# Optimization experiments

Measured on AMD Instinct MI355X. Metric: run time of the kernel, lower is better.

## Reference

```python
"""One inference step (2 interleaved layers) of a chunk-causal hybrid streaming encoder.

Layer i uses token mixer (i mod 2): layer 0 = stick-breaking attention (no positional
encoding, strictly causal per frame), layer 1 = differential attention with ALiBi and a
block-causal chunk mask (CHUNK = 64). Every layer: pre-RMSNorm -> token mixer -> residual,
pre-RMSNorm -> squared-ReLU MLP (4*D) -> residual. One final RMSNorm.

Inputs:
  x_prompt (BATCH, SEQ, D_MODEL)          first SEQ frames of BATCH new streams (positions 0..SEQ-1)
  x_sample (DEC_BATCH, DEC_SEQ, D_MODEL)  next DEC_SEQ frames of DEC_BATCH running streams
                                          (positions PAST_LEN..PAST_LEN+DEC_SEQ-1)
  cache_k, cache_v (DEPTH, DEC_BATCH, PAST_LEN, D_MODEL)  per-layer K / V rows of the PAST_LEN cached
                                          frames, head-partitioned by that layer's mixer
  weights: norm_attn (DEPTH,D), w_qkv (DEPTH,D,3D), w_o (DEPTH,D,D), lambda_q1/k1/q2/k2
           (DEPTH//2, DIFF_QK_DIM), subln_g (DEPTH//2, DIFF_V_DIM), norm_mlp (DEPTH,D),
           w_up (DEPTH,D,4D), w_down (DEPTH,4D,D), norm_final (D,)
Returns the tuple
  (y_prompt    (BATCH, SEQ, D_MODEL),
   y_sample    (DEC_BATCH, DEC_SEQ, D_MODEL),
   new_k_prompt (DEPTH, BATCH, SEQ, D_MODEL),  new_v_prompt (DEPTH, BATCH, SEQ, D_MODEL),
   new_k_sample (DEPTH, DEC_BATCH, DEC_SEQ, D_MODEL), new_v_sample (DEPTH, DEC_BATCH, DEC_SEQ, D_MODEL))
"""
import math
import jax, jax.numpy as jnp
from jax import lax
import numpy as np

D_MODEL = 2048
BATCH = 4
SEQ = 8192
DEPTH = 2
DEC_BATCH = 8
DEC_SEQ = 16
PAST_LEN = 2048

CHUNK = 64
Q_BLOCK = 128
N_MIXERS = 2
SB_HEADS = 16
SB_HEAD_DIM = D_MODEL // SB_HEADS
DIFF_HEADS = 8
DIFF_QK_DIM = D_MODEL // (2 * DIFF_HEADS)
DIFF_V_DIM = 2 * DIFF_QK_DIM
D_FF = 4 * D_MODEL
N_DIFF_LAYERS = DEPTH // N_MIXERS
NORM_EPS = 1e-6
SUBLN_EPS = 1e-5


def rmsnorm(x, g, eps=NORM_EPS):
    xf = x.astype(jnp.float32)
    y = xf * lax.rsqrt(jnp.mean(xf * xf, axis=-1, keepdims=True) + eps)
    return (y * g.astype(jnp.float32)).astype(x.dtype)


def alibi_slopes(n):
    return jnp.asarray(np.array([2.0 ** (-8.0 * (i + 1) / n) for i in range(n)], dtype=np.float32))


def diff_lambda_init(layer_idx):
    return 0.8 - 0.6 * math.exp(-0.3 * layer_idx)


def stick_breaking_attn(q, k, v, q_pos, k_pos):
    z = jnp.einsum("bqhd,bkhd->bhqk", q.astype(jnp.float32), k.astype(jnp.float32)) * (SB_HEAD_DIM ** -0.5)
    allowed = k_pos[None, :] < q_pos[:, None]
    log_fail = jnp.where(allowed, jax.nn.log_sigmoid(-z), 0.0)
    suffix = lax.cumsum(log_fail, axis=3, reverse=True) - log_fail
    w = jnp.where(allowed, jnp.exp(jax.nn.log_sigmoid(z) + suffix), 0.0)
    out = jnp.einsum("bhqk,bkhd->bqhd", w, v.astype(jnp.float32))
    return out.astype(q.dtype)


def diff_attn(q, k, v, q_pos, k_pos, lam, subln_g, lambda_init):
    B, Tq = q.shape[:2]
    Tk = k.shape[1]
    s = jnp.einsum("bqhd,bkhd->bhqk", q.astype(jnp.float32), k.astype(jnp.float32)) * (DIFF_QK_DIM ** -0.5)
    slopes = jnp.repeat(alibi_slopes(DIFF_HEADS), 2)
    dist = jnp.abs(q_pos[:, None] - k_pos[None, :]).astype(jnp.float32)
    allowed = (k_pos[None, :] // CHUNK) <= (q_pos[:, None] // CHUNK)
    s = jnp.where(allowed, s - slopes[:, None, None] * dist, -jnp.inf)
    p = jax.nn.softmax(s, axis=-1).reshape(B, DIFF_HEADS, 2, Tq, Tk)
    w = p[:, :, 0] - lam * p[:, :, 1]
    o = jnp.einsum("bhqk,bkhd->bqhd", w, v.astype(jnp.float32))
    o = rmsnorm(o, subln_g, SUBLN_EPS) * (1.0 - lambda_init)
    return o.astype(q.dtype)


def sweep_query_blocks(attn_fn, q, q_pos):
    B, T = q.shape[:2]
    if T <= Q_BLOCK:
        return attn_fn(q, q_pos)
    nb = T // Q_BLOCK
    qb = jnp.moveaxis(q.reshape(B, nb, Q_BLOCK, *q.shape[2:]), 1, 0)
    pb = q_pos.reshape(nb, Q_BLOCK)
    ob = lax.map(lambda a: attn_fn(a[0], a[1]), (qb, pb))
    ob = jnp.moveaxis(ob, 0, 1)
    return ob.reshape(B, T, *ob.shape[3:])


def trunk_layer(i, x, past_k, past_v, q_pos, k_pos, g_attn, w_qkv_i, w_o_i,
                lq1, lk1, lq2, lk2, subln_g, g_mlp, w_up_i, w_down_i):
    B, T, _ = x.shape
    h = rmsnorm(x, g_attn)
    q, k, v = jnp.split(h @ w_qkv_i, 3, axis=-1)
    k_all = k if past_k is None else jnp.concatenate([past_k.astype(k.dtype), k], axis=1)
    v_all = v if past_v is None else jnp.concatenate([past_v.astype(v.dtype), v], axis=1)
    Tk = k_all.shape[1]
    if i % N_MIXERS == 0:
        qh = q.reshape(B, T, SB_HEADS, SB_HEAD_DIM)
        kh = k_all.reshape(B, Tk, SB_HEADS, SB_HEAD_DIM)
        vh = v_all.reshape(B, Tk, SB_HEADS, SB_HEAD_DIM)
        fn = lambda qb, pb: stick_breaking_attn(qb, kh, vh, pb, k_pos)
    else:
        j = i // N_MIXERS
        lam = (jnp.exp(jnp.sum(lq1[j].astype(jnp.float32) * lk1[j].astype(jnp.float32)))
               - jnp.exp(jnp.sum(lq2[j].astype(jnp.float32) * lk2[j].astype(jnp.float32)))
               + diff_lambda_init(i))
        qh = q.reshape(B, T, 2 * DIFF_HEADS, DIFF_QK_DIM)
        kh = k_all.reshape(B, Tk, 2 * DIFF_HEADS, DIFF_QK_DIM)
        vh = v_all.reshape(B, Tk, DIFF_HEADS, DIFF_V_DIM)
        g_sub = subln_g[j]
        li = diff_lambda_init(i)
        fn = lambda qb, pb: diff_attn(qb, kh, vh, pb, k_pos, lam, g_sub, li)
    mix = sweep_query_blocks(fn, qh, q_pos).reshape(B, T, D_MODEL)
    x = x + mix @ w_o_i
    h2 = rmsnorm(x, g_mlp)
    x = x + jnp.square(jax.nn.relu(h2 @ w_up_i)) @ w_down_i
    return x, k, v


def setup_inputs(seed: int = 0) -> dict:
    key = jax.random.key(seed)
    ks = jax.random.split(key, 16)
    f32 = jnp.float32
    nd = max(N_DIFF_LAYERS, 1) if DEPTH > 1 else N_DIFF_LAYERS
    return {
        "x_prompt": jax.random.normal(ks[0], (BATCH, SEQ, D_MODEL), f32),
        "x_sample": jax.random.normal(ks[1], (DEC_BATCH, DEC_SEQ, D_MODEL), f32),
        "cache_k": jax.random.normal(ks[2], (DEPTH, DEC_BATCH, PAST_LEN, D_MODEL), f32),
        "cache_v": jax.random.normal(ks[3], (DEPTH, DEC_BATCH, PAST_LEN, D_MODEL), f32),
        "norm_attn": 1.0 + 0.01 * jax.random.normal(ks[4], (DEPTH, D_MODEL), f32),
        "w_qkv": jax.random.normal(ks[5], (DEPTH, D_MODEL, 3 * D_MODEL), f32) * D_MODEL ** -0.5,
        "w_o": jax.random.normal(ks[6], (DEPTH, D_MODEL, D_MODEL), f32) * D_MODEL ** -0.5,
        "lambda_q1": 0.1 * jax.random.normal(ks[7], (nd, DIFF_QK_DIM), f32),
        "lambda_k1": 0.1 * jax.random.normal(ks[8], (nd, DIFF_QK_DIM), f32),
        "lambda_q2": 0.1 * jax.random.normal(ks[9], (nd, DIFF_QK_DIM), f32),
        "lambda_k2": 0.1 * jax.random.normal(ks[10], (nd, DIFF_QK_DIM), f32),
        "subln_g": 1.0 + 0.01 * jax.random.normal(ks[11], (nd, DIFF_V_DIM), f32),
        "norm_mlp": 1.0 + 0.01 * jax.random.normal(ks[12], (DEPTH, D_MODEL), f32),
        "w_up": jax.random.normal(ks[13], (DEPTH, D_MODEL, D_FF), f32) * D_MODEL ** -0.5,
        "w_down": jax.random.normal(ks[14], (DEPTH, D_FF, D_MODEL), f32) * D_FF ** -0.5,
        "norm_final": 1.0 + 0.01 * jax.random.normal(ks[15], (D_MODEL,), f32),
    }


def reference(x_prompt, x_sample, cache_k, cache_v, norm_attn, w_qkv, w_o,
              lambda_q1, lambda_k1, lambda_q2, lambda_k2, subln_g,
              norm_mlp, w_up, w_down, norm_final):
    t_p = x_prompt.shape[1]
    t_s = x_sample.shape[1]
    past = cache_k.shape[2]
    pos_p = jnp.arange(t_p, dtype=jnp.int32)
    pos_s = past + jnp.arange(t_s, dtype=jnp.int32)
    pos_s_keys = jnp.arange(past + t_s, dtype=jnp.int32)
    xp, xs = x_prompt, x_sample
    kp, vp, ksm, vsm = [], [], [], []
    for i in range(DEPTH):
        shared = (norm_attn[i], w_qkv[i], w_o[i], lambda_q1, lambda_k1, lambda_q2, lambda_k2,
                  subln_g, norm_mlp[i], w_up[i], w_down[i])
        xp, k_new, v_new = trunk_layer(i, xp, None, None, pos_p, pos_p, *shared)
        xs, k_s, v_s = trunk_layer(i, xs, cache_k[i], cache_v[i], pos_s, pos_s_keys, *shared)
        kp.append(k_new); vp.append(v_new); ksm.append(k_s); vsm.append(v_s)
    y_prompt = rmsnorm(xp, norm_final)
    y_sample = rmsnorm(xs, norm_final)
    return (y_prompt, y_sample, jnp.stack(kp), jnp.stack(vp), jnp.stack(ksm), jnp.stack(vsm))
```

## Files before the change

kernel.hip:

```cpp
#include <hip/hip_runtime.h>
#include <cstdio>
#include <cstdint>
constexpr int D = 2048, BATCH = 4, SEQ = 8192, DEC_B = 8, DEC_T = 16, PAST = 2048, FF = 8192;
constexpr int MP = BATCH * SEQ;
constexpr int MS = DEC_B * DEC_T;
constexpr int MV = MP + MS;
constexpr int M = 33024;
constexpr size_t QKV_WS_Q = (size_t)451 << 20, QKV_WS_STRIDE = (size_t)129 << 20;
constexpr size_t QKV_OUT_KP = (size_t)MV * D, QKV_OUT_VP = QKV_OUT_KP + 2 * (size_t)MP * D, QKV_OUT_KS = QKV_OUT_VP + 2 * (size_t)MP * D, QKV_OUT_VS = QKV_OUT_KS + 2 * (size_t)MS * D;
namespace pg8 {
#define PG8_LAS __attribute__((address_space(3)))
typedef unsigned short bf16_t;
typedef short bf16x8 __attribute__((ext_vector_type(8)));
typedef float f32x4 __attribute__((ext_vector_type(4)));
typedef unsigned u32x4 __attribute__((ext_vector_type(4)));
constexpr int BM = 256, BK = 64, HALF = 128, HTB = HALF * BK * 2  , STAGE_BYTES = 8 * HTB, NXCD = 8, WGM = 8;

__host__ __device__ __forceinline__ int lds_byte(int r, int c) { const int st = (r >> 4) * 2 + (c >> 5), rr = r & 15, cc = c & 31, ob = rr * 64 + cc * 2; return st * 1024 + (ob ^ (((ob >> 9) & 1) << 5)); }
__host__ __device__ __forceinline__ void stage_rc(int b, int& R, int& C) { const int st = b / 1024, sb = b % 1024, swz = sb ^ (((sb >> 9) & 1) << 5); R = (st >> 1) * 16 + swz / 64; C = (st & 1) * 32 + (swz % 64) / 2; }
__host__ __device__ __forceinline__ int perm32(int rho) { const int n = rho >> 4, i = rho & 15; return 8 * (i >> 2) + 4 * n + (i & 3); }

struct Unit { int pm, pn; };
struct Gemm { const bf16_t* A; const bf16_t* Bt; int M, N, K; };

// ... 189 lines not shown
#ifndef PG8_SP2
#define PG8_SP2 true
#endif
#ifndef PG8_ALIGN
#define PG8_ALIGN true
#endif
constexpr int NWAVES = 8;
#ifndef MK_N_LAUNCHES
#define MK_N_LAUNCHES 1
#endif
constexpr int N_PHASES = 15;
constexpr bool ONE_LAUNCH = (MK_N_LAUNCHES == 1);

constexpr size_t MiB = 1u << 20;
constexpr size_t WS_CTL = 0, CTL_ZERO_BYTES = 1 * MiB;
constexpr size_t WS_W = 2 * MiB;
constexpr size_t W_LAYER = 96 * MiB, W_QKV = 0, W_O = 24 * MiB, W_UP = 32 * MiB, W_DN = 64 * MiB;
constexpr size_t WS_XN = 194 * MiB;
constexpr size_t WS_CK = 323 * MiB, WS_CV = 387 * MiB;
constexpr size_t WS_Q = 451 * MiB, WS_K = 580 * MiB, WS_V = 709 * MiB;
constexpr size_t WS_H = WS_Q;
constexpr size_t WS_END = 967 * MiB;
static_assert(WS_H + (size_t)M * FF * 2 <= WS_END && WS_V + (size_t)M * D * 2 <= WS_END && WS_XN + (size_t)M * D * 2 <= WS_CK && WS_W + 2 * W_LAYER <= WS_XN, "d_ws map");
static_assert(QKV_WS_Q == WS_Q && WS_K == WS_Q + QKV_WS_STRIDE && WS_V == WS_Q + 2 * QKV_WS_STRIDE, "QKV epilogue map");
constexpr int CW_TMO = 0;
constexpr int CW_BAR = 4096;

constexpr size_t OUT_Y = 0, OUT_KP = (size_t)MV * D, OUT_VP = OUT_KP + 2 * (size_t)MP * D, OUT_KS = OUT_VP + 2 * (size_t)MP * D, OUT_VS = OUT_KS + 2 * (size_t)MS * D, OUT_END = OUT_VS + 2 * (size_t)MS * D;
static_assert(OUT_KP == QKV_OUT_KP && OUT_VP == QKV_OUT_VP && OUT_KS == QKV_OUT_KS && OUT_VS == QKV_OUT_VS, "QKV epilogue map");

constexpr int RING_OFF = 0, RING_BYTES = 131072;
constexpr int LDSCTL_OFF = RING_BYTES;
constexpr int GTAB_OFF = LDSCTL_OFF + 1024;
constexpr int LDS_BYTES = 147456;
static_assert(GTAB_OFF + 1024 <= LDS_BYTES, "LDS map");

#define GAS __attribute__((address_space(1)))
#define LAS __attribute__((address_space(3)))
typedef unsigned short bf16;
typedef unsigned v4u __attribute__((ext_vector_type(4)));
typedef unsigned v2u __attribute__((ext_vector_type(2)));
typedef float f32x4 __attribute__((ext_vector_type(4)));
typedef GAS unsigned gu32;
#define RLX_AGENT __ATOMIC_RELAXED, __HIP_MEMORY_SCOPE_AGENT
#define LDS_WAIT() asm volatile("s_waitcnt lgkmcnt(0)" ::: "memory")
#define VM_WAIT() asm volatile("s_waitcnt vmcnt(0)" ::: "memory")
typedef float f32x2_t __attribute__((ext_vector_type(2))); typedef __bf16 bf16x2_t __attribute__((ext_vector_type(2)));
__device__ __forceinline__ unsigned pk2(float lo, float hi) { f32x2_t v = {lo, hi}; bf16x2_t b = __builtin_convertvector(v, bf16x2_t); return __builtin_bit_cast(unsigned, b); }
__device__ __forceinline__ float wave_sum(float v) {
#pragma unroll
    for (int o = 1; o < 64; o <<= 1) v += __shfl_xor(v, o);
    return v;
}
#define XB_TMO      128
#define XB_XCNT(j)  (256  + 64 * (j))
#define XB_XSUB(j)  (1280 + 64 * (j))
#define XB_XGEN(j)  (2304 + 64 * (j))
#define XB_TOP      3328
#define XB_TOPGEN   3392
#define XCD_BAR_WORDS 3456
#define XB_SPIN_CAP (1u << 18)

__device__ __forceinline__ unsigned xb_ld(unsigned* p)              { return __hip_atomic_load(p, __ATOMIC_RELAXED, __HIP_MEMORY_SCOPE_AGENT); }
__device__ __forceinline__ unsigned xb_add(unsigned* p, unsigned v) { return __hip_atomic_fetch_add(p, v, __ATOMIC_RELAXED, __HIP_MEMORY_SCOPE_AGENT); }
__device__ __forceinline__ unsigned xb_xcc_id() { return (unsigned)__builtin_amdgcn_s_getreg((3 << 11) | 20) & 0xFu; }
#define XB_SPIN(cond, bar) do { unsigned _sp = 0; while (cond) { __builtin_amdgcn_s_sleep(1); \
    if ((++_sp & 255u) == 0u) { if (xb_ld(&(bar)[XB_TMO])) break; if (_sp > XB_SPIN_CAP) { atomicAdd(&(bar)[XB_TMO], 1u); break; } } } } while (0)

struct XcdBarrier {
    unsigned* bar; unsigned x;
    volatile LAS unsigned* st;
};

__device__ __forceinline__ XcdBarrier xcd_barrier_post(unsigned* bar, volatile LAS unsigned* st) {
    XcdBarrier b; b.bar = bar; b.x = xb_xcc_id(); b.st = st;
    if (threadIdx.x == 0) (void)xb_add(&bar[XB_XCNT(b.x)], 1u);
    return b;
}
__device__ __forceinline__ void xcd_barrier_complete(unsigned* bar, unsigned x, unsigned& nloc, unsigned& nx) {
    const unsigned G = gridDim.x * gridDim.y * gridDim.z;
    unsigned sum, cnt, mine, sp = 0u;
    for (;;) {
        sum = 0u; cnt = 0u; mine = 0u;
#pragma unroll
        for (unsigned j = 0; j < 16; ++j) { const unsigned c = xb_ld(&bar[XB_XCNT(j)]); sum += c; cnt += (c > 0u) ? 1u : 0u; mine = (j == x) ? c : mine; }
        if (sum == G) break;
        __builtin_amdgcn_s_sleep(1);
        if ((++sp & 255u) == 0u) { if (xb_ld(&bar[XB_TMO])) break; if (sp > XB_SPIN_CAP) { atomicAdd(&bar[XB_TMO], 1u); break; } }
    }
    nloc = mine > 0u ? mine : 1u; nx = cnt > 0u ? cnt : 1u;
}

__device__ __forceinline__ void xcd_barrier(const XcdBarrier& b) {
    asm volatile("s_waitcnt vmcnt(0)" ::: "memory");
    __syncthreads();
    if (threadIdx.x == 0) {
        unsigned* bar = b.bar;
        __builtin_amdgcn_s_waitcnt(0);
        unsigned nloc = b.st[0], nx = b.st[1];
        if (nloc == 0u) { xcd_barrier_complete(bar, b.x, nloc, nx); b.st[0] = nloc; b.st[1] = nx; }
        const unsigned old = xb_add(&bar[XB_XSUB(b.x)], 1u);
        const unsigned gen = old / nloc;
        if (old + 1u == (gen + 1u) * nloc) {
            __builtin_amdgcn_fence(__ATOMIC_RELEASE, "agent");
            asm volatile("s_waitcnt vmcnt(0)" ::: "memory");
            const unsigned og = xb_add(&bar[XB_TOP], 1u);
            const unsigned tg = og / nx;
            if (og + 1u == (tg + 1u) * nx) xb_add(&bar[XB_TOPGEN], 1u);
            else XB_SPIN(xb_ld(&bar[XB_TOPGEN]) == tg, bar);
            __builtin_amdgcn_fence(__ATOMIC_ACQUIRE, "agent");
            xb_add(&bar[XB_XGEN(b.x)], 1u);
            asm volatile("s_waitcnt vmcnt(0)" ::: "memory");
        } else {
            XB_SPIN(xb_ld(&bar[XB_XGEN(b.x)]) == gen, bar);
            __builtin_amdgcn_fence(__ATOMIC_ACQUIRE, "agent");
            asm volatile("s_waitcnt vmcnt(0)" ::: "memory");
        }
    }
    __syncthreads();
}
namespace att {
typedef short bf16x8 __attribute__((ext_vector_type(8)));
typedef short s16x4 __attribute__((ext_vector_type(4)));
typedef short v4i16_t __attribute__((ext_vector_type(4)));
typedef float f32x16 __attribute__((ext_vector_type(16)));
typedef LAS unsigned char* lptr;
constexpr float LOG2E = 1.4426950408889634f;
constexpr float QSCALE = 0.08838834764831845f * 1.4426950408889634f;
constexpr float SB_DONE = -150.0f;

__device__ __forceinline__ s16x4 vtr(const LAS unsigned char* p) { return __builtin_bit_cast(s16x4, __builtin_amdgcn_ds_read_tr16_b64_v4i16((LAS v4i16_t*)p)); }
__device__ __forceinline__ float swap_lo(float x, float& other_hi) { auto rr = __builtin_amdgcn_permlane32_swap(__float_as_uint(x), __float_as_uint(x), false, false); other_hi = __uint_as_float(rr[1]); return __uint_as_float(rr[0]); }

template <int KW, int VW, int TK> struct KVStage {
    static constexpr int KBYTES = TK * KW * 2, VBYTES = TK * VW * 2, BUF = KBYTES + VBYTES, NK = KBYTES / 8192, NV = VBYTES / 8192, VDB = TK * 64  ;
    unsigned voffK[NK], voffV[NV];
    __device__ __forceinline__ void init(int wid, int lane) {
#pragma unroll
        for (int j = 0; j < NK; ++j) { const int pos = (wid * NK + j) * 64 + lane; int row, c16;
            if (KW == 128) { row = pos >> 4; c16 = (pos & 15) ^ (row & 15); } else { row = pos >> 5; c16 = ((pos >> 4) & 1) * 16 + ((pos & 15) ^ (row & 15)); }
            voffK[j] = (unsigned)(row * D + c16 * 8) * 2u; }
#pragma unroll
        for (int j = 0; j < NV; ++j) { const int pos = (wid * NV + j) * 64 + lane; const int dblk = pos / (TK * 4), row = (pos >> 2) % TK, sub = pos & 3;
            voffV[j] = (unsigned)(row * D + (dblk * 4 + sub) * 8) * 2u; }
    }
    __device__ __forceinline__ void issue(lptr buf, const bf16* kp, const bf16* vp, int wid) const {
#pragma unroll
        for (int j = 0; j < NK; ++j) __builtin_amdgcn_global_load_lds((const unsigned*)((const char*)kp + voffK[j]), (LAS unsigned*)(buf + (wid * NK + j) * 1024), 16, 0, 0);
#pragma unroll
        for (int j = 0; j < NV; ++j) __builtin_amdgcn_global_load_lds((const unsigned*)((const char*)vp + voffV[j]), (LAS unsigned*)(buf + KBYTES + (wid * NV + j) * 1024), 16, 0, 0);
    }
};

template <int KPITCH> __device__ __forceinline__ void qkt1(f32x16& p, const LAS unsigned char* Kb, int mp, const bf16x8* qr, int r32, int hi) {
    const int xk = (r32 & 15) << 4; const LAS unsigned char* k0 = Kb + r32 * KPITCH + mp * 256;
#pragma unroll
    for (int ks = 0; ks < 8; ++ks) { const int cb = (ks * 32 + hi * 16) ^ xk;
        const bf16x8 a0 = *(const LAS bf16x8*)(k0 + cb);
        p = __builtin_amdgcn_mfma_f32_32x32x16_bf16(a0, qr[ks], p, 0, 0, 0); }
}
template <int NDB, int NS, int VDB> __device__ __forceinline__ void pv(f32x16* o, const LAS unsigned char* Vb, int lane, const bf16x8* pf) {
    const LAS unsigned char* vb = Vb + (4 * (lane >> 5) + ((lane & 15) >> 2)) * 64 + ((lane >> 4) & 1) * 32 + (lane & 3) * 8;
#pragma unroll
    for (int db = 0; db < NDB; ++db)
#pragma unroll
        for (int s = 0; s < NS; ++s) { const s16x4 lo = vtr(vb + db * VDB + s * 1024), hi4 = vtr(vb + db * VDB + s * 1024 + 512);
            const bf16x8 vf = (bf16x8){lo[0], lo[1], lo[2], lo[3], hi4[0], hi4[1], hi4[2], hi4[3]};
            o[db] = __builtin_amdgcn_mfma_f32_32x32x16_bf16(vf, pf[s], o[db], 0, 0, 0);
            if (NDB == 8 && (db & 1) == 1 && s == NS - 1) __builtin_amdgcn_sched_barrier(0); }
}
__device__ __forceinline__ void pack_p(bf16x8* pf, const f32x16& p) {
#pragma unroll
    for (int s = 0; s < 2; ++s) { v4u a;
        a.x = pk2(p[8 * s + 0], p[8 * s + 1]); a.y = pk2(p[8 * s + 2], p[8 * s + 3]); a.z = pk2(p[8 * s + 4], p[8 * s + 5]); a.w = pk2(p[8 * s + 6], p[8 * s + 7]);
        pf[s] = __builtin_bit_cast(bf16x8, a); }
}

template <bool SAMPLE>
__device__ __forceinline__ void sb_unit(lptr ring, volatile LAS int* flags, const bf16* Qb, const bf16* Kb, const bf16* Vb, const bf16* CK, const bf16* CV, bf16* Ob,
                                        int b, int h, int qb, int wid, int lane) {
    KVStage<128, 128, 64> st; st.init(wid, lane);
    constexpr int BUF = KVStage<128, 128, 64>::BUF, KBYTES = KVStage<128, 128, 64>::KBYTES;
    const int r32 = lane & 31, hi = lane >> 5;
    const int qbase = SAMPLE ? PAST : 256 * qb + 32 * wid;
    const int qpos = qbase + r32;
    const size_t qrow = SAMPLE ? (size_t)(MP + 16 * b + r32) : (size_t)b * SEQ + qpos;
    const bool live = SAMPLE ? (wid == 0) : true;
    const bool rvalid = SAMPLE ? (wid == 0 && r32 < 16) : true;
    const int jt_hi = SAMPLE ? 32 : 4 * qb + 3;
    const int coff = h * 128;
    bf16x8 qr[8];
#pragma unroll
    for (int ks = 0; ks < 8; ++ks) qr[ks] = *(const bf16x8*)(Qb + qrow * D + coff + ks * 16 + hi * 8);
    f32x16 o[4];
#pragma unroll
    for (int i = 0; i < 4; ++i) o[i] = f32x16{};
    float C = 0.f;
#define SB_TILE_PTRS(jt_, kp_, vp_) do { size_t off_; \
        if (!SAMPLE) { off_ = ((size_t)b * SEQ + 64 * (size_t)(jt_)) * D + coff; kp_ = Kb + off_; vp_ = Vb + off_; } \
        else if ((jt_) == 32) { off_ = (size_t)(MP + 16 * b) * D + coff; kp_ = Kb + off_; vp_ = Vb + off_; } \
        else { off_ = ((size_t)b * PAST + 64 * (size_t)(jt_)) * D + coff; kp_ = CK + off_; vp_ = CV + off_; } } while (0)
    int jt = jt_hi, it = 0;
    { const bf16 *kp, *vp; SB_TILE_PTRS(jt, kp, vp); st.issue(ring, kp, vp, wid); }
    VM_WAIT(); __syncthreads();
    bool wdone = !live;
    for (;;) {
        const lptr cur = ring + (it & 1) * BUF, nxt = ring + ((it & 1) ^ 1) * BUF;
        const bool has_next = jt > 0;
        if (has_next) { const bf16 *kp, *vp; SB_TILE_PTRS(jt - 1, kp, vp); st.issue(nxt, kp, vp, wid); }
        const int kmin = 64 * jt;
        if (!wdone && kmin < qbase + 31) {
            f32x16 p0 = f32x16{}, p1 = f32x16{};
            qkt1<256>(p0, cur, 0, qr, r32, hi); qkt1<256>(p1, cur + 32 * 256, 0, qr, r32, hi);
            f32x16 L0, L1;
#pragma unroll
            for (int r = 0; r < 16; ++r) {
                const float z0 = p0[r], z1 = p1[r];
                L0[r] = -(fmaxf(z0, 0.f) + __builtin_amdgcn_logf(1.0f + __builtin_amdgcn_exp2f(-fabsf(z0))));
                L1[r] = -(fmaxf(z1, 0.f) + __builtin_amdgcn_logf(1.0f + __builtin_amdgcn_exp2f(-fabsf(z1)))); }
            const bool need_mask = (kmin + 63 >= qbase);
            if (need_mask) {
                const float df = (float)(qpos - kmin - 4 * hi);
#pragma unroll
                for (int r = 0; r < 16; ++r) { const float c = (float)((r & 3) + 8 * (r >> 2));
                    const float f0 = __builtin_amdgcn_fmed3f(df - c, 0.f, 1.f), f1 = __builtin_amdgcn_fmed3f(df - (c + 32.f), 0.f, 1.f);
                    L0[r] *= f0; p0[r] += f0 * 1e30f - 1e30f; L1[r] *= f1; p1[r] += f1 * 1e30f - 1e30f; } }
            float T[8];
#pragma unroll
            for (int g = 0; g < 4; ++g) {
                L0[4 * g + 2] += L0[4 * g + 3]; L0[4 * g + 1] += L0[4 * g + 2]; L0[4 * g] += L0[4 * g + 1]; T[g] = L0[4 * g];
                L1[4 * g + 2] += L1[4 * g + 3]; L1[4 * g + 1] += L1[4 * g + 2]; L1[4 * g] += L1[4 * g + 1]; T[4 + g] = L1[4 * g]; }
            float off[8]; float run = 0.f;
#pragma unroll
            for (int g = 7; g >= 0; --g) { float t1; const float t0 = swap_lo(T[g], t1); off[g] = C + run + (hi == 0 ? t1 : 0.f); run += t0 + t1; }
#pragma unroll
            for (int g = 0; g < 4; ++g)
#pragma unroll
                for (int i = 0; i < 4; ++i) { const int r = 4 * g + i;
                    p0[r] = __builtin_amdgcn_exp2f(p0[r] + L0[r] + off[g]);
                    p1[r] = __builtin_amdgcn_exp2f(p1[r] + L1[r] + off[4 + g]); }
            C += run;
            bf16x8 pf[4]; pack_p(pf, p0); pack_p(pf + 2, p1);
            pv<4, 4, 4096>(o, cur + KBYTES, lane, pf);
            wdone = __all((!rvalid) || (C < SB_DONE));
        }
        if (lane == 0) flags[(it & 1) * 8 + wid] = wdone ? 1 : 0;
        VM_WAIT(); LDS_WAIT(); __syncthreads();
        if (!has_next) break;
        int all = 1;
#pragma unroll
        for (int w = 0; w < 8; ++w) all &= flags[(it & 1) * 8 + w];
        if (all) break;
        --jt; ++it;
    }
#undef SB_TILE_PTRS
    if (rvalid) {
#pragma unroll
        for (int db = 0; db < 4; ++db)
#pragma unroll
            for (int gq = 0; gq < 4; ++gq) { v2u w; w.x = pk2(o[db][4 * gq], o[db][4 * gq + 1]); w.y = pk2(o[db][4 * gq + 2], o[db][4 * gq + 3]);
                *(v2u*)(Ob + qrow * D + coff + 32 * db + 8 * gq + 4 * hi) = w; }
    }
}

template <bool SAMPLE>
__device__ __forceinline__ void diff_unit(lptr ring, const LAS float* gtab, const bf16* Qb, const bf16* Kb, const bf16* Vb, const bf16* CK, const bf16* CV, bf16* Ob,
                                          int b, int h8, int qb, float lam, int wid, int lane) {
    asm volatile("" : "+v"(lane));
    KVStage<256, 256, 32> st; st.init(wid, lane);
    constexpr int BUF = KVStage<256, 256, 32>::BUF, KBYTES = KVStage<256, 256, 32>::KBYTES, VDB = KVStage<256, 256, 32>::VDB;
    const int r32 = lane & 31, hi = lane >> 5, mp = wid >> 2, sb = wid & 3;
    const int qbase = SAMPLE ? PAST : 128 * qb + 32 * sb;
    const int qpos = qbase + r32;
    const size_t qrow = SAMPLE ? (size_t)(MP + 16 * b + r32) : (size_t)b * SEQ + qpos;
    const bool live = SAMPLE ? (sb == 0) : true;
    const bool rvalid = SAMPLE ? (sb == 0 && r32 < 16) : true;
    const int wchunk = SAMPLE ? 32 : (qbase >> 6);
    const int jt_hi = SAMPLE ? 64 : 4 * qb + 3;
    const int coff = h8 * 256;
    const float slope2 = __builtin_amdgcn_exp2f(-(float)(h8 + 1)) * LOG2E;
    const int xk = (r32 & 15) << 4;
    const lptr qs = ring + 65536 + wid * 8192 + lane * 16;
#pragma unroll
    for (int ks = 0; ks < 8; ++ks) *(LAS bf16x8*)(qs + ks * 1024) = *(const bf16x8*)(Qb + qrow * D + coff + mp * 128 + ks * 16 + hi * 8);
    f32x16 o[8];
#pragma unroll
    for (int i = 0; i < 8; ++i) o[i] = f32x16{};
    float m = -INFINITY, l = 0.f;
#define DF_TILE_PTRS(jt_, kp_, vp_) do { size_t off_; \
        if (!SAMPLE) { off_ = ((size_t)b * SEQ + 32 * (size_t)(jt_)) * D + coff; kp_ = Kb + off_; vp_ = Vb + off_; } \
        else if ((jt_) == 64) { off_ = (size_t)(MP + 16 * b) * D + coff; kp_ = Kb + off_; vp_ = Vb + off_; } \
        else { off_ = ((size_t)b * PAST + 32 * (size_t)(jt_)) * D + coff; kp_ = CK + off_; vp_ = CV + off_; } } while (0)
    { const bf16 *kp, *vp; DF_TILE_PTRS(jt_hi, kp, vp); st.issue(ring, kp, vp, wid); }
    VM_WAIT(); LDS_WAIT(); __syncthreads();
    int it = 0;
    for (int jt = jt_hi; jt >= 0; --jt, ++it) {
        const lptr cur = ring + (it & 1) * BUF, nxt = ring + ((it & 1) ^ 1) * BUF;
        if (jt > 0) { const bf16 *kp, *vp; DF_TILE_PTRS(jt - 1, kp, vp); st.issue(nxt, kp, vp, wid); }
        if (live && (jt >> 1) <= wchunk) {
            f32x16 p = f32x16{};
            { const LAS unsigned char* k0 = cur + r32 * 512 + mp * 256;
#pragma unroll
              for (int ks = 0; ks < 8; ++ks) { const int cb = (ks * 32 + hi * 16) ^ xk;
                  p = __builtin_amdgcn_mfma_f32_32x32x16_bf16(*(const LAS bf16x8*)(k0 + cb), *(const LAS bf16x8*)(qs + ks * 1024), p, 0, 0, 0); } }
            const float dqf = (float)(qpos - 32 * jt - 4 * hi);
#pragma unroll
            for (int r = 0; r < 16; ++r) { const float c = (float)((r & 3) + 8 * (r >> 2)); p[r] = fmaf(-slope2, fabsf(dqf - c), p[r]); }
            if (SAMPLE && jt == 64) {
#pragma unroll
                for (int r = 8; r < 16; ++r) p[r] = -INFINITY; }
            float tm = p[0];
#pragma unroll
            for (int r = 1; r < 16; ++r) tm = fmaxf(tm, p[r]);
            { float t1; const float t0 = swap_lo(tm, t1); tm = fmaxf(t0, t1); }
            if (__any(tm > m)) { const float mn = fmaxf(m, tm); const float alpha = __builtin_amdgcn_exp2f(m - mn); m = mn; l *= alpha;
#pragma unroll
                for (int db = 0; db < 8; ++db)
#pragma unroll
                    for (int r = 0; r < 16; ++r) o[db][r] *= alpha; }
            float ps = 0.f;
#pragma unroll
            for (int r = 0; r < 16; ++r) { p[r] = __builtin_amdgcn_exp2f(p[r] - m); ps += p[r]; }
            l += ps;
            bf16x8 pf[2]; pack_p(pf, p);
            pv<8, 2, VDB>(o, cur + KBYTES, lane, pf);
        }
        VM_WAIT(); LDS_WAIT(); __syncthreads();
    }
#undef DF_TILE_PTRS
    { float t1; const float t0 = swap_lo(l, t1); l = t0 + t1; }
    const float inv = live ? 1.0f / l : 0.f;
    const lptr xb = ring + sb * 32768 + lane * 16;
    if (mp == 1) { const float sc = lam * inv;
#pragma unroll
        for (int v = 0; v < 32; ++v) { const int db = v >> 2, gq = v & 3; f32x4 x = {o[db][4 * gq] * sc, o[db][4 * gq + 1] * sc, o[db][4 * gq + 2] * sc, o[db][4 * gq + 3] * sc};
            *(LAS f32x4*)(xb + v * 1024) = x; } }
    LDS_WAIT(); __syncthreads();
    if (mp == 0) { float ss = 0.f;
#pragma unroll
        for (int v = 0; v < 32; ++v) { const int db = v >> 2, gq = v & 3; const f32x4 x = *(const LAS f32x4*)(xb + v * 1024);
#pragma unroll
            for (int e = 0; e < 4; ++e) { const float y = o[db][4 * gq + e] * inv - x[e]; o[db][4 * gq + e] = y; ss += y * y; }
            if ((v & 3) == 3) asm volatile("" ::: "memory"); }
        { float t1; const float t0 = swap_lo(ss, t1); ss = t0 + t1; }
        const float rs = 1.0f / sqrtf(ss * (1.0f / 256.0f) + 1e-5f);
        if (rvalid) {
#pragma unroll
            for (int v = 0; v < 32; ++v) { const int db = v >> 2, gq = v & 3; const int d0 = 32 * db + 8 * gq + 4 * hi; const f32x4 g4 = *(const LAS f32x4*)(gtab + d0);
                v2u w; w.x = pk2(o[db][4 * gq] * rs * g4[0], o[db][4 * gq + 1] * rs * g4[1]); w.y = pk2(o[db][4 * gq + 2] * rs * g4[2], o[db][4 * gq + 3] * rs * g4[3]);
                *(v2u*)(Ob + qrow * D + coff + d0) = w;
                if ((v & 3) == 3) asm volatile("" ::: "memory"); } }
    }
    LDS_WAIT(); __syncthreads();
}
}
__device__ __forceinline__ void transpose_item(const float* W, int K, int N, bf16* WT, LAS float* scr, int item, int lane) {
    const int nblk = N / 32, kb = item / nblk, nb = item % nblk, k0 = 64 * kb, n0 = 32 * nb;
#pragma unroll 8
    for (int i = 0; i < 32; ++i) { const int kk = 2 * i + (lane >> 5); scr[kk * 33 + (lane & 31)] = W[(size_t)(k0 + kk) * N + n0 + (lane & 31)]; }
    LDS_WAIT(); asm volatile("" ::: "memory");
    const int c = lane & 7;
#pragma unroll
    for (int j = 0; j < 4; ++j) { const int n = (lane >> 3) + 8 * j; const LAS float* s = scr + (8 * c) * 33 + n;
        v4u o; o.x = pk2(s[0 * 33], s[1 * 33]); o.y = pk2(s[2 * 33], s[3 * 33]); o.z = pk2(s[4 * 33], s[5 * 33]); o.w = pk2(s[6 * 33], s[7 * 33]);
        *(v4u*)(WT + (size_t)(n0 + n) * K + k0 + 8 * c) = o; }
    LDS_WAIT(); asm volatile("" ::: "memory");
}
__device__ __forceinline__ void xn_rows(const float* srcp, const float* srcs, const float* g, bf16* XN, int gw, int NGW, int lane) {
    for (int m = gw; m < M; m += NGW) {
        v2u* o8 = (v2u*)(XN + (size_t)m * D) + lane;
        if (m < MV) {
            const f32x4* xr = (const f32x4*)(m < MP ? srcp + (size_t)m * D : srcs + (size_t)(m - MP) * D) + lane;
            f32x4 v[8]; float ss = 0.f;
#pragma unroll
            for (int j = 0; j < 8; ++j) { v[j] = xr[64 * j]; ss += (v[j].x * v[j].x + v[j].y * v[j].y) + (v[j].z * v[j].z + v[j].w * v[j].w); }
            const float rs = 1.0f / sqrtf(wave_sum(ss) * (1.0f / D) + 1e-6f);
#pragma unroll
            for (int j = 0; j < 8; ++j) { const f32x4 gv = ((const f32x4*)g)[lane + 64 * j]; v2u w; w.x = pk2(v[j].x * rs * gv.x, v[j].y * rs * gv.y); w.y = pk2(v[j].z * rs * gv.z, v[j].w * rs * gv.w); o8[64 * j] = w; }
        } else {
#pragma unroll
            for (int j = 0; j < 8; ++j) o8[64 * j] = (v2u){0u, 0u};
        }
    }
}
__device__ __forceinline__ void final_rows(float* X, const float* g, int gw, int NGW, int lane) {
    for (int m = gw; m < MV; m += NGW) {
        f32x4* xr = (f32x4*)(X + (size_t)m * D) + lane;
        f32x4 v[8]; float ss = 0.f;
#pragma unroll
        for (int j = 0; j < 8; ++j) { v[j] = xr[64 * j]; ss += (v[j].x * v[j].x + v[j].y * v[j].y) + (v[j].z * v[j].z + v[j].w * v[j].w); }
        const float rs = 1.0f / sqrtf(wave_sum(ss) * (1.0f / D) + 1e-6f);
#pragma unroll
        for (int j = 0; j < 8; ++j) { const f32x4 gv = ((const f32x4*)g)[lane + 64 * j]; xr[64 * j] = (v[j] * rs) * gv; }
    }
}
__device__ __forceinline__ void cache_convert(const float* ck, const float* cv, bf16* CK, bf16* CV, size_t gt, size_t NT) {
    constexpr size_t NCH = (size_t)DEC_B * PAST * D / 8;
    for (size_t i = gt; i < 2 * NCH; i += NT) { const bool t = i >= NCH; const size_t c = t ? i - NCH : i;
        const f32x4* s = (const f32x4*)((t ? cv : ck) + c * 8); const f32x4 a = s[0], b2 = s[1];
        v4u o; o.x = pk2(a.x, a.y); o.y = pk2(a.z, a.w); o.z = pk2(b2.x, b2.y); o.w = pk2(b2.z, b2.w);
        *(v4u*)((t ? CV : CK) + c * 8) = o; }
}

struct Args { const float* in[16]; float* out; unsigned char* ws; int ph_lo, ph_hi; };
template <int L>
__device__ __forceinline__ void layer_phases(const Args& args, LAS unsigned char* lds, volatile LAS int* flags, LAS float* gtab, const XcdBarrier& bar, int lo, int hi, int G, int vcu, int tid, int lane, int wave) {
#define IN(k) (lo <= (k) && (k) < hi)
#define SEAM(k) do { if (ONE_LAUNCH && IN(k) && IN((k) + 1)) xcd_barrier(bar); } while (0)
    unsigned char* ws = args.ws;
    const float* x_prompt = args.in[0]; const float* x_sample = args.in[1];
    float* X = args.out + OUT_Y;
    bf16* XN = (bf16*)(ws + WS_XN); bf16* CK = (bf16*)(ws + WS_CK); bf16* CV = (bf16*)(ws + WS_CV);
    bf16* Qb = (bf16*)(ws + WS_Q); bf16* Kb = (bf16*)(ws + WS_K); bf16* Vb = (bf16*)(ws + WS_V); bf16* Hb = (bf16*)(ws + WS_H);
    const int gw = vcu * NWAVES + wave, NGW = G * NWAVES;
    const size_t gt = (size_t)vcu * (NWAVES * 64) + tid, NT = (size_t)G * (NWAVES * 64);

        const int pb = 1 + 7 * L;
        unsigned char* wl = ws + WS_W + (size_t)L * W_LAYER;
        const bf16* Wqkv_t = (const bf16*)(wl + W_QKV); const bf16* Wo_t = (const bf16*)(wl + W_O); const bf16* Wup_t = (const bf16*)(wl + W_UP); const bf16* Wdn_t = (const bf16*)(wl + W_DN);
        if (IN(pb)) {
            pg8::Gemm g{XN, Wqkv_t, M, 3 * D, D}; pg8::StaticOrder S; S.init(M, 3 * D, G, (int)blockIdx.x);
            pg8::EpiQKV E{ws, args.out, L, att::QSCALE};
            pg8::gemm_phase<pg8::EpiQKV, pg8::StaticOrder, PG8_ALIGN, PG8_SP2>(lds + RING_OFF, g, S, E);
        }
        SEAM(pb);
        if (IN(pb + 1)) {
            if (L == 0) {
                for (int u = vcu; u < 2048; u += G) att::sb_unit<false>(lds + RING_OFF, flags, Qb, Kb, Vb, CK, CV, Qb, u >> 9, (u >> 5) & 15, u & 31, wave, lane);
                for (int u = vcu; u < 128; u += G) att::sb_unit<true>(lds + RING_OFF, flags, Qb, Kb, Vb, CK, CV, Qb, u >> 4, u & 15, 0, wave, lane);
            } else {
                constexpr float LAMBDA_INIT = 0.35550906759096926f;
                float s1 = args.in[7][lane] * args.in[8][lane] + args.in[7][lane + 64] * args.in[8][lane + 64];
                float s2 = args.in[9][lane] * args.in[10][lane] + args.in[9][lane + 64] * args.in[10][lane + 64];
                s1 = wave_sum(s1); s2 = wave_sum(s2);
                const float lam = expf(s1) - expf(s2) + LAMBDA_INIT;
                if (tid < 256) gtab[tid] = args.in[11][tid] * (1.0f - LAMBDA_INIT);
                LDS_WAIT(); __syncthreads();
                for (int idx = vcu; idx < 2048; idx += G) { const int ip = 7 - (idx >> 8), v = idx & 255, grp = v >> 3, s = v & 7; const int qb = 8 * ip + ((ip & 1) ? 7 - s : s);
                    att::diff_unit<false>(lds + RING_OFF, gtab, Qb, Kb, Vb, CK, CV, Qb, grp >> 3, grp & 7, qb, lam, wave, lane); }
                for (int v = vcu; v < 64; v += G) att::diff_unit<true>(lds + RING_OFF, gtab, Qb, Kb, Vb, CK, CV, Qb, v >> 3, v & 7, 0, lam, wave, lane);
            }
        }
        SEAM(pb + 1);
        if (IN(pb + 2)) {
            pg8::Gemm g{Qb, Wo_t, M, D, D}; pg8::StaticOrder S; S.init(M, D, G, (int)blockIdx.x);
            pg8::EpiResid E{L == 0 ? x_prompt : X, L == 0 ? x_sample : X + (size_t)MP * D, X};
            pg8::gemm_phase<pg8::EpiResid, pg8::StaticOrder, PG8_ALIGN, PG8_SP2>(lds + RING_OFF, g, S, E);
        }
        SEAM(pb + 2);
        if (IN(pb + 3)) xn_rows(X, X + (size_t)MP * D, args.in[12] + (size_t)L * D, XN, gw, NGW, lane);
        SEAM(pb + 3);
        if (IN(pb + 4)) {
            pg8::Gemm g{XN, Wup_t, M, FF, D}; pg8::StaticOrder S; S.init(M, FF, G, (int)blockIdx.x);
            pg8::EpiRelu2 E{Hb, FF};
            pg8::gemm_phase<pg8::EpiRelu2, pg8::StaticOrder, PG8_ALIGN, PG8_SP2>(lds + RING_OFF, g, S, E);
        }
        SEAM(pb + 4);
        if (IN(pb + 5)) {
            pg8::Gemm g{Hb, Wdn_t, M, D, FF}; pg8::StaticOrder S; S.init(M, D, G, (int)blockIdx.x);
            pg8::EpiResid E{X, X + (size_t)MP * D, X};
            pg8::gemm_phase<pg8::EpiResid, pg8::StaticOrder, PG8_ALIGN, PG8_SP2>(lds + RING_OFF, g, S, E);
        }
        SEAM(pb + 5);
        if (IN(pb + 6)) {
            if (L == 0) { cache_convert(args.in[2] + (size_t)DEC_B * PAST * D, args.in[3] + (size_t)DEC_B * PAST * D, CK, CV, gt, NT);
                          xn_rows(X, X + (size_t)MP * D, args.in[4] + D, XN, gw, NGW, lane); }
            else final_rows(X, args.in[15], gw, NGW, lane);
        }
        if (L == 0) SEAM(pb + 6);

#undef IN
#undef SEAM
}

__global__ void __launch_bounds__(NWAVES * 64, 2) fwd_kernel(Args args) {
    extern __shared__ __attribute__((aligned(16))) unsigned char lds_raw[];
    LAS unsigned char* lds = (LAS unsigned char*)lds_raw;
    volatile LAS unsigned* MISC = (volatile LAS unsigned*)(lds + LDSCTL_OFF);
    volatile LAS int* flags = (volatile LAS int*)(lds + LDSCTL_OFF + 128);
    LAS float* gtab = (LAS float*)(lds + GTAB_OFF);
    const int tid = threadIdx.x, lane = tid & 63, wave = __builtin_amdgcn_readfirstlane(tid >> 6);
    const int G = gridDim.x; const int bx = blockIdx.x; const int vcu = (G % 8 == 0) ? (bx % 8) * (G / 8) + bx / 8 : bx;
    for (int u = tid; u < 128; u += NWAVES * 64) ((LAS unsigned*)(lds + LDSCTL_OFF))[u] = 0u;
    __syncthreads();
    unsigned char* ws = args.ws;
    gu32* ctl = (gu32*)(ws + WS_CTL);
    XcdBarrier bar; bar.bar = (unsigned*)ctl + CW_BAR; bar.x = 0; bar.st = nullptr;
    if (ONE_LAUNCH) bar = xcd_barrier_post((unsigned*)ctl + CW_BAR, MISC + 8);
    const int lo = args.ph_lo, hi = args.ph_hi;
#define IN(k) (lo <= (k) && (k) < hi)
#define SEAM(k) do { if (ONE_LAUNCH && IN(k) && IN((k) + 1)) xcd_barrier(bar); } while (0)
    const float* x_prompt = args.in[0]; const float* x_sample = args.in[1];
    float* X = args.out + OUT_Y;
    bf16* XN = (bf16*)(ws + WS_XN); bf16* CK = (bf16*)(ws + WS_CK); bf16* CV = (bf16*)(ws + WS_CV);
    bf16* Qb = (bf16*)(ws + WS_Q); bf16* Kb = (bf16*)(ws + WS_K); bf16* Vb = (bf16*)(ws + WS_V); bf16* Hb = (bf16*)(ws + WS_H);
    const int gw = vcu * NWAVES + wave, NGW = G * NWAVES;
    const size_t gt = (size_t)vcu * (NWAVES * 64) + tid, NT = (size_t)G * (NWAVES * 64);

    if (IN(0)) {
        LAS float* scr = (LAS float*)(lds + RING_OFF + wave * 16384);
        constexpr int I_QKV = (D / 64) * (3 * D / 32), I_O = (D / 64) * (D / 32), I_UP = (D / 64) * (FF / 32), I_DN = (FF / 64) * (D / 32), I_L = I_QKV + I_O + I_UP + I_DN;
        for (int it = gw; it < 2 * I_L; it += NGW) {
            const int L = it / I_L; int r = it % I_L; unsigned char* wl = ws + WS_W + (size_t)L * W_LAYER;
            if (r < I_QKV) { transpose_item(args.in[5] + (size_t)L * D * 3 * D, D, 3 * D, (bf16*)(wl + W_QKV), scr, r, lane); continue; } r -= I_QKV;
            if (r < I_O) { transpose_item(args.in[6] + (size_t)L * D * D, D, D, (bf16*)(wl + W_O), scr, r, lane); continue; } r -= I_O;
            if (r < I_UP) { transpose_item(args.in[13] + (size_t)L * D * FF, D, FF, (bf16*)(wl + W_UP), scr, r, lane); continue; } r -= I_UP;
            transpose_item(args.in[14] + (size_t)L * FF * D, FF, D, (bf16*)(wl + W_DN), scr, r, lane);
        }
        cache_convert(args.in[2], args.in[3], CK, CV, gt, NT);
        xn_rows(x_prompt, x_sample, args.in[4], XN, gw, NGW, lane);
    }
    SEAM(0);

    layer_phases<0>(args, lds, flags, gtab, bar, lo, hi, G, vcu, tid, lane, wave);
    layer_phases<1>(args, lds, flags, gtab, bar, lo, hi, G, vcu, tid, lane, wave);
#undef IN
#undef SEAM
}

extern "C" void kernel_launch(void* const* d_in, const int* in_sizes, int n_in, void* d_out, int out_size, void* d_ws, size_t ws_size, hipStream_t stream) {
    static int grid = 0;
    if (grid == 0) {
        if (n_in != 16 || (size_t)out_size != OUT_END || ws_size < WS_END) { fprintf(stderr, "kernel_launch: unexpected shapes (n_in %d out %d ws %zu)\n", n_in, out_size, ws_size); grid = -1; return; }
        int dev = 0, cus = 0;
        if (hipGetDevice(&dev) != hipSuccess || hipDeviceGetAttribute(&cus, hipDeviceAttributeMultiprocessorCount, dev) != hipSuccess) { grid = -1; return; }
        if (hipFuncSetAttribute((const void*)fwd_kernel, hipFuncAttributeMaxDynamicSharedMemorySize, LDS_BYTES) != hipSuccess) { fprintf(stderr, "kernel_launch: hipFuncSetAttribute failed\n"); grid = -1; return; }
        int per_cu = 0;
        if (hipOccupancyMaxActiveBlocksPerMultiprocessor(&per_cu, (const void*)fwd_kernel, NWAVES * 64, LDS_BYTES) != hipSuccess || per_cu < 1) fprintf(stderr, "kernel_launch: occupancy query says %d\n", per_cu);
        (void)hipGetLastError();
        grid = cus;
    }
    if (grid < 0) return;
    (void)hipMemsetAsync((char*)d_ws + WS_CTL, 0, CTL_ZERO_BYTES, stream);
    Args a{};
    for (int i = 0; i < 16; ++i) a.in[i] = (const float*)d_in[i];
    a.out = (float*)d_out; a.ws = (unsigned char*)d_ws;
    if (ONE_LAUNCH) { a.ph_lo = 0; a.ph_hi = N_PHASES; hipLaunchKernelGGL(fwd_kernel, dim3(grid), dim3(NWAVES * 64), LDS_BYTES, stream, a); }
    else for (int p = 0; p < N_PHASES; ++p) { a.ph_lo = p; a.ph_hi = p + 1; hipLaunchKernelGGL(fwd_kernel, dim3(grid), dim3(NWAVES * 64), LDS_BYTES, stream, a); }
}
```

Measured before the change: 9.050 ms.

## Split decode rows into skinny split-K GEMM path and add duplication probe hooks

The big tiled GEMMs now cover only the prompt rows (MP). The 128 decode rows are handled by a new skinny split-K MFMA routine that reduces partial sums through LDS and runs its own epilogues, so the main GEMM no longer pays for a padded 256-row tail tile. Padding rows past MV in the Q/K/V buffers are zeroed up front. A sched_barrier is added in the diff-attention QK^T loop, and PROBE_DUP compile flags (off by default) can duplicate phases for timing. The skinny path may leave CUs underused and adds extra syncs per tile.

```diff
diff --git a/kernel.hip b/kernel.hip
--- a/kernel.hip
+++ b/kernel.hip
@@ -515,7 +515,8 @@
             { const LAS unsigned char* k0 = cur + r32 * 512 + mp * 256;
 #pragma unroll
               for (int ks = 0; ks < 8; ++ks) { const int cb = (ks * 32 + hi * 16) ^ xk;
-                  p = __builtin_amdgcn_mfma_f32_32x32x16_bf16(*(const LAS bf16x8*)(k0 + cb), *(const LAS bf16x8*)(qs + ks * 1024), p, 0, 0, 0); } }
+                  p = __builtin_amdgcn_mfma_f32_32x32x16_bf16(*(const LAS bf16x8*)(k0 + cb), *(const LAS bf16x8*)(qs + ks * 1024), p, 0, 0, 0);
+                  if ((ks & 1) == 1) __builtin_amdgcn_sched_barrier(0); } }
             const float dqf = (float)(qpos - 32 * jt - 4 * hi);
 #pragma unroll
             for (int r = 0; r < 16; ++r) { const float c = (float)((r & 3) + 8 * (r >> 2)); p[r] = fmaf(-slope2, fabsf(dqf - c), p[r]); }
@@ -616,8 +617,50 @@
 }
 
 struct Args { const float* in[16]; float* out; unsigned char* ws; int ph_lo, ph_hi; };
+struct SkQKV { unsigned char* ws; float* out; int L; float qscale;
+    __device__ __forceinline__ void operator()(int row, int col, float v) const { const int t = col >> 11, c = col & 2047;
+        bf16* ob = (bf16*)(ws + QKV_WS_Q + (size_t)t * QKV_WS_STRIDE) + (size_t)row * D + c;
+        const float sv = t == 0 ? v * qscale : v; *ob = (bf16)(pk2(sv, 0.f) & 0xffffu);
+        if (t != 0) { float* fs = out + (t == 1 ? QKV_OUT_KS : QKV_OUT_VS) + (size_t)L * MS * D; fs[(size_t)(row - MP) * D + c] = v; } } };
+struct SkResid { const float* rs; float* out;
+    __device__ __forceinline__ void operator()(int row, int col, float v) const { const size_t i = (size_t)(row - MP) * D + col; out[i] = rs[i] + v; } };
+struct SkRelu2 { bf16* O; int ldc;
+    __device__ __forceinline__ void operator()(int row, int col, float v) const { const float a = fmaxf(v, 0.f); O[(size_t)row * ldc + col] = (bf16)(pk2(a * a, 0.f) & 0xffffu); } };
+template <class Epi>
+__device__ __forceinline__ void skinny_phase(LAS unsigned char* ring, const bf16* A, const bf16* Bt, int N, int K, const Epi& E, int vcu, int G, int wave, int lane) {
+    typedef short bf16x8 __attribute__((ext_vector_type(8))); typedef float f32x16 __attribute__((ext_vector_type(16)));
+    const int ntile = 4 * (N / 32), r32 = lane & 31, hi = lane >> 5, kw = K / 8;
+    LAS float* red = (LAS float*)ring;
+    for (int t = vcu; t < ntile; t += G) {
+        const int mb = t & 3, nb = t >> 2;
+        const bf16* ap = A + (size_t)(MP + 32 * mb + r32) * K + wave * kw + hi * 8;
+        const bf16* bp = Bt + (size_t)(32 * nb + r32) * K + wave * kw + hi * 8;
+        f32x16 acc = f32x16{};
+        for (int k0 = 0; k0 < kw; k0 += 256) {
+            bf16x8 a[16], b[16];
+#pragma unroll
+            for (int j = 0; j < 16; ++j) { a[j] = *(const bf16x8*)(ap + k0 + 16 * j); b[j] = *(const bf16x8*)(bp + k0 + 16 * j); }
+#pragma unroll
+            for (int j = 0; j < 16; ++j) acc = __builtin_amdgcn_mfma_f32_32x32x16_bf16(a[j], b[j], acc, 0, 0, 0);
+        }
+#pragma unroll
+        for (int r = 0; r < 16; ++r) red[(wave * 16 + r) * 64 + lane] = acc[r];
+        LDS_WAIT(); __syncthreads();
+        float v0 = 0.f, v1 = 0.f;
+#pragma unroll
+        for (int w = 0; w < 8; ++w) { v0 += red[(w * 16 + 2 * wave) * 64 + lane]; v1 += red[(w * 16 + 2 * wave + 1) * 64 + lane]; }
+        const int r0 = 2 * wave, row0 = MP + 32 * mb + (r0 & 3) + 8 * (r0 >> 2) + 4 * hi, col = 32 * nb + r32;
+        E(row0, col, v0); E(row0 + 1, col, v1);
+        LDS_WAIT(); __syncthreads();
+    }
+}
+
+#ifndef PROBE_DUP
+#define PROBE_DUP 0
+#endif
 template <int L>
-__device__ __forceinline__ void layer_phases(const Args& args, LAS unsigned char* lds, volatile LAS int* flags, LAS float* gtab, const XcdBarrier& bar, int lo, int hi, int G, int vcu, int tid, int lane, int wave) {
+__device__ __forceinline__ void layer_phases(const Args& args, LAS unsigned char* lds, volatile LAS int* flags, LAS float* gtab, const XcdBarrier& bar, int lo, int hi, int G, int vcu, int tid0, int lane0, int wave) {
+#define PHASE_LOCALS int tid = tid0, lane = lane0; asm volatile("" : "+v"(tid), "+v"(lane));
 #define IN(k) (lo <= (k) && (k) < hi)
 #define SEAM(k) do { if (ONE_LAUNCH && IN(k) && IN((k) + 1)) xcd_barrier(bar); } while (0)
     unsigned char* ws = args.ws;
@@ -626,21 +669,30 @@
     bf16* XN = (bf16*)(ws + WS_XN); bf16* CK = (bf16*)(ws + WS_CK); bf16* CV = (bf16*)(ws + WS_CV);
     bf16* Qb = (bf16*)(ws + WS_Q); bf16* Kb = (bf16*)(ws + WS_K); bf16* Vb = (bf16*)(ws + WS_V); bf16* Hb = (bf16*)(ws + WS_H);
     const int gw = vcu * NWAVES + wave, NGW = G * NWAVES;
-    const size_t gt = (size_t)vcu * (NWAVES * 64) + tid, NT = (size_t)G * (NWAVES * 64);
 
         const int pb = 1 + 7 * L;
         unsigned char* wl = ws + WS_W + (size_t)L * W_LAYER;
         const bf16* Wqkv_t = (const bf16*)(wl + W_QKV); const bf16* Wo_t = (const bf16*)(wl + W_O); const bf16* Wup_t = (const bf16*)(wl + W_UP); const bf16* Wdn_t = (const bf16*)(wl + W_DN);
-        if (IN(pb)) {
-            pg8::Gemm g{XN, Wqkv_t, M, 3 * D, D}; pg8::StaticOrder S; S.init(M, 3 * D, G, (int)blockIdx.x);
+        constexpr bool DUPG = (L == 0) && (PROBE_DUP & 2), DUPA = (L == 0 ? (PROBE_DUP & 8) : (PROBE_DUP & 4)) != 0, DUPT = (L == 0) && (PROBE_DUP & 16);
+        bf16* const DUMMY_O = (bf16*)(ws + WS_V + (size_t)M * D * 2);
+        float* const DUMMY_X = (float*)(ws + WS_XN);
+        if (IN(pb)) { PHASE_LOCALS
+#pragma unroll
+            for (int rep = 0; rep < (DUPG ? 2 : 1); ++rep) {
+            pg8::Gemm g{XN, Wqkv_t, MP, 3 * D, D}; pg8::StaticOrder S; S.init(MP, 3 * D, G, (int)blockIdx.x);
             pg8::EpiQKV E{ws, args.out, L, att::QSCALE};
             pg8::gemm_phase<pg8::EpiQKV, pg8::StaticOrder, PG8_ALIGN, PG8_SP2>(lds + RING_OFF, g, S, E);
+            skinny_phase(lds + RING_OFF, XN, Wqkv_t, 3 * D, D, SkQKV{ws, args.out, L, att::QSCALE}, vcu, G, wave, lane);
+            }
         }
         SEAM(pb);
-        if (IN(pb + 1)) {
+        if (IN(pb + 1)) { PHASE_LOCALS
             if (L == 0) {
-                for (int u = vcu; u < 2048; u += G) att::sb_unit<false>(lds + RING_OFF, flags, Qb, Kb, Vb, CK, CV, Qb, u >> 9, (u >> 5) & 15, u & 31, wave, lane);
-                for (int u = vcu; u < 128; u += G) att::sb_unit<true>(lds + RING_OFF, flags, Qb, Kb, Vb, CK, CV, Qb, u >> 4, u & 15, 0, wave, lane);
+#pragma unroll
+                for (int rep = 0; rep < (DUPA ? 2 : 1); ++rep) { bf16* const Ob = (DUPA && rep == 0) ? DUMMY_O : Qb;
+                for (int u = vcu; u < 2048; u += G) att::sb_unit<false>(lds + RING_OFF, flags, Qb, Kb, Vb, CK, CV, Ob, u >> 9, (u >> 5) & 15, u & 31, wave, lane);
+                for (int u = vcu; u < 128; u += G) att::sb_unit<true>(lds + RING_OFF, flags, Qb, Kb, Vb, CK, CV, Ob, u >> 4, u & 15, 0, wave, lane);
+                }
             } else {
                 constexpr float LAMBDA_INIT = 0.35550906759096926f;
                 float s1 = args.in[7][lane] * args.in[8][lane] + args.in[7][lane + 64] * args.in[8][lane + 64];
@@ -649,39 +701,58 @@
                 const float lam = expf(s1) - expf(s2) + LAMBDA_INIT;
                 if (tid < 256) gtab[tid] = args.in[11][tid] * (1.0f - LAMBDA_INIT);
                 LDS_WAIT(); __syncthreads();
+#pragma unroll
+                for (int rep = 0; rep < (DUPA ? 2 : 1); ++rep) { bf16* const Ob = (DUPA && rep == 0) ? DUMMY_O : Qb;
                 for (int idx = vcu; idx < 2048; idx += G) { const int ip = 7 - (idx >> 8), v = idx & 255, grp = v >> 3, s = v & 7; const int qb = 8 * ip + ((ip & 1) ? 7 - s : s);
-                    att::diff_unit<false>(lds + RING_OFF, gtab, Qb, Kb, Vb, CK, CV, Qb, grp >> 3, grp & 7, qb, lam, wave, lane); }
-                for (int v = vcu; v < 64; v += G) att::diff_unit<true>(lds + RING_OFF, gtab, Qb, Kb, Vb, CK, CV, Qb, v >> 3, v & 7, 0, lam, wave, lane);
+                    att::diff_unit<false>(lds + RING_OFF, gtab, Qb, Kb, Vb, CK, CV, Ob, grp >> 3, grp & 7, qb, lam, wave, lane); }
+                for (int v = vcu; v < 64; v += G) att::diff_unit<true>(lds + RING_OFF, gtab, Qb, Kb, Vb, CK, CV, Ob, v >> 3, v & 7, 0, lam, wave, lane);
+                }
             }
         }
         SEAM(pb + 1);
-        if (IN(pb + 2)) {
-            pg8::Gemm g{Qb, Wo_t, M, D, D}; pg8::StaticOrder S; S.init(M, D, G, (int)blockIdx.x);
+        if (IN(pb + 2)) { PHASE_LOCALS
+#pragma unroll
+            for (int rep = 0; rep < (DUPG ? 2 : 1); ++rep) {
+            pg8::Gemm g{Qb, Wo_t, MP, D, D}; pg8::StaticOrder S; S.init(MP, D, G, (int)blockIdx.x);
             pg8::EpiResid E{L == 0 ? x_prompt : X, L == 0 ? x_sample : X + (size_t)MP * D, X};
             pg8::gemm_phase<pg8::EpiResid, pg8::StaticOrder, PG8_ALIGN, PG8_SP2>(lds + RING_OFF, g, S, E);
+            skinny_phase(lds + RING_OFF, Qb, Wo_t, D, D, SkResid{L == 0 ? x_sample : X + (size_t)MP * D, X + (size_t)MP * D}, vcu, G, wave, lane);
+            }
         }
         SEAM(pb + 2);
-        if (IN(pb + 3)) xn_rows(X, X + (size_t)MP * D, args.in[12] + (size_t)L * D, XN, gw, NGW, lane);
+        if (IN(pb + 3)) { PHASE_LOCALS xn_rows(X, X + (size_t)MP * D, args.in[12] + (size_t)L * D, XN, gw, NGW, lane); if (DUPT) xn_rows(X, X + (size_t)MP * D, args.in[12] + (size_t)L * D, XN, gw, NGW, lane); }
         SEAM(pb + 3);
-        if (IN(pb + 4)) {
-            pg8::Gemm g{XN, Wup_t, M, FF, D}; pg8::StaticOrder S; S.init(M, FF, G, (int)blockIdx.x);
+        if (IN(pb + 4)) { PHASE_LOCALS
+#pragma unroll
+            for (int rep = 0; rep < (DUPG ? 2 : 1); ++rep) {
+            pg8::Gemm g{XN, Wup_t, MP, FF, D}; pg8::StaticOrder S; S.init(MP, FF, G, (int)blockIdx.x);
             pg8::EpiRelu2 E{Hb, FF};
             pg8::gemm_phase<pg8::EpiRelu2, pg8::StaticOrder, PG8_ALIGN, PG8_SP2>(lds + RING_OFF, g, S, E);
+            skinny_phase(lds + RING_OFF, XN, Wup_t, FF, D, SkRelu2{Hb, FF}, vcu, G, wave, lane);
+            }
         }
         SEAM(pb + 4);
-        if (IN(pb + 5)) {
-            pg8::Gemm g{Hb, Wdn_t, M, D, FF}; pg8::StaticOrder S; S.init(M, D, G, (int)blockIdx.x);
-            pg8::EpiResid E{X, X + (size_t)MP * D, X};
+        if (IN(pb + 5)) { PHASE_LOCALS
+#pragma unroll
+            for (int rep = 0; rep < (DUPG ? 2 : 1); ++rep) {
+            pg8::Gemm g{Hb, Wdn_t, MP, D, FF}; pg8::StaticOrder S; S.init(MP, D, G, (int)blockIdx.x);
+            pg8::EpiResid E{X, X + (size_t)MP * D, (DUPG && rep == 0) ? DUMMY_X : X};
             pg8::gemm_phase<pg8::EpiResid, pg8::StaticOrder, PG8_ALIGN, PG8_SP2>(lds + RING_OFF, g, S, E);
+            skinny_phase(lds + RING_OFF, Hb, Wdn_t, D, FF, SkResid{X + (size_t)MP * D, ((DUPG && rep == 0) ? DUMMY_X : X) + (size_t)MP * D}, vcu, G, wave, lane);
+            }
         }
         SEAM(pb + 5);
-        if (IN(pb + 6)) {
-            if (L == 0) { cache_convert(args.in[2] + (size_t)DEC_B * PAST * D, args.in[3] + (size_t)DEC_B * PAST * D, CK, CV, gt, NT);
-                          xn_rows(X, X + (size_t)MP * D, args.in[4] + D, XN, gw, NGW, lane); }
+        if (IN(pb + 6)) { PHASE_LOCALS
+            if (L == 0) {
+#pragma unroll
+                for (int rep = 0; rep < (DUPT ? 2 : 1); ++rep) {
+                cache_convert(args.in[2] + (size_t)DEC_B * PAST * D, args.in[3] + (size_t)DEC_B * PAST * D, CK, CV, (size_t)vcu * (NWAVES * 64) + tid, (size_t)G * (NWAVES * 64));
+                xn_rows(X, X + (size_t)MP * D, args.in[4] + D, XN, gw, NGW, lane); } }
             else final_rows(X, args.in[15], gw, NGW, lane);
         }
         if (L == 0) SEAM(pb + 6);
 
+#undef PHASE_LOCALS
 #undef IN
 #undef SEAM
 }
@@ -708,9 +779,10 @@
     bf16* XN = (bf16*)(ws + WS_XN); bf16* CK = (bf16*)(ws + WS_CK); bf16* CV = (bf16*)(ws + WS_CV);
     bf16* Qb = (bf16*)(ws + WS_Q); bf16* Kb = (bf16*)(ws + WS_K); bf16* Vb = (bf16*)(ws + WS_V); bf16* Hb = (bf16*)(ws + WS_H);
     const int gw = vcu * NWAVES + wave, NGW = G * NWAVES;
-    const size_t gt = (size_t)vcu * (NWAVES * 64) + tid, NT = (size_t)G * (NWAVES * 64);
 
     if (IN(0)) {
+#pragma unroll
+        for (int rep = 0; rep < ((PROBE_DUP & 1) ? 2 : 1); ++rep) {
         LAS float* scr = (LAS float*)(lds + RING_OFF + wave * 16384);
         constexpr int I_QKV = (D / 64) * (3 * D / 32), I_O = (D / 64) * (D / 32), I_UP = (D / 64) * (FF / 32), I_DN = (FF / 64) * (D / 32), I_L = I_QKV + I_O + I_UP + I_DN;
         for (int it = gw; it < 2 * I_L; it += NGW) {
@@ -720,8 +792,11 @@
             if (r < I_UP) { transpose_item(args.in[13] + (size_t)L * D * FF, D, FF, (bf16*)(wl + W_UP), scr, r, lane); continue; } r -= I_UP;
             transpose_item(args.in[14] + (size_t)L * FF * D, FF, D, (bf16*)(wl + W_DN), scr, r, lane);
         }
-        cache_convert(args.in[2], args.in[3], CK, CV, gt, NT);
+        cache_convert(args.in[2], args.in[3], CK, CV, (size_t)vcu * (NWAVES * 64) + tid, (size_t)G * (NWAVES * 64));
         xn_rows(x_prompt, x_sample, args.in[4], XN, gw, NGW, lane);
+        for (int i = vcu * (NWAVES * 64) + tid; i < 3 * (M - MV) * D / 8; i += G * (NWAVES * 64)) { const int t = i / ((M - MV) * D / 8), c = i % ((M - MV) * D / 8);
+            *(v4u*)(ws + WS_Q + (size_t)t * (WS_K - WS_Q) + ((size_t)MV * D + (size_t)c * 8) * 2) = (v4u){0u, 0u, 0u, 0u}; }
+        }
     }
     SEAM(0);
 
```

Result: faster. 8.799 ms (-2.8%).
